# Performance work log

Measured on AMD Instinct MI355X. Metric: run time of the kernel, lower is better.

The kernel has to match this reference:

```python
"""Hybrid decoder residual block (DEPTH layers), Griffin-style parallel gated branches.

Per layer:
  h  = x + RMSNorm_post_mix( MixerBlock( RMSNorm_pre_mix(x) ) )
  out = h + RMSNorm_post_ffn( SwiGLU( RMSNorm_pre_ffn(h) ) )
MixerBlock: one combined input projection whose columns are partitioned into
  [attn q | attn k | attn v | gMLP channel projection (u,v) | gate_attn | gate_gmlp].
  Branch A: causal sliding-window (128) grouped-query attention with ALiBi and
            learned per-head attention sinks, computed in banded 128-blocks.
  Branch B: chunked (128) causal gMLP spatial gating u * (W_s LN(v) + b), one
            lower-triangular 128x128 W_s per channel group.
  Each branch is projected to D_MODEL, merged by per-channel sigmoid gates
  computed from the normalised input, then one output projection.
Inputs: x (BATCH, SEQ, D_MODEL) float32; weights stacked with a leading DEPTH axis.
Output: (BATCH, SEQ, D_MODEL).
"""
import jax, jax.numpy as jnp
from jax import lax
import numpy as np

D_MODEL = 1024
BATCH = 32
SEQ = 2048
DEPTH = 1

EPS = 1e-6
LN_EPS = 1e-5
N_Q_HEADS = 8
N_KV_HEADS = 2
HEAD_DIM = 64
Q_PER_KV = N_Q_HEADS // N_KV_HEADS
ATTN_WIDTH = N_Q_HEADS * HEAD_DIM
KV_WIDTH = N_KV_HEADS * HEAD_DIM
WINDOW = 128
BLOCK = 128
GMLP_GROUPS = 4
GMLP_GROUP_WIDTH = 128
GMLP_WIDTH = GMLP_GROUPS * GMLP_GROUP_WIDTH
CHUNK = 128
D_FF = -(-8 * D_MODEL // (3 * 256)) * 256
IN_WIDTH = ATTN_WIDTH + 2 * KV_WIDTH + 2 * GMLP_WIDTH + 2 * D_MODEL


def rms_norm(x, g):
    xf = x.astype(jnp.float32)
    y = xf * lax.rsqrt(jnp.mean(xf * xf, axis=-1, keepdims=True) + EPS)
    return (y * g.astype(jnp.float32)).astype(x.dtype)


def layer_norm(x, g, b):
    xf = x.astype(jnp.float32)
    mu = jnp.mean(xf, axis=-1, keepdims=True)
    var = jnp.mean(jnp.square(xf - mu), axis=-1, keepdims=True)
    y = (xf - mu) * lax.rsqrt(var + LN_EPS)
    return (y * g.astype(jnp.float32) + b.astype(jnp.float32)).astype(x.dtype)


def alibi_slopes(n_heads):
    return 2.0 ** (-8.0 * jnp.arange(1, n_heads + 1, dtype=jnp.float32) / n_heads)


def banded_sink_attention(q, k, v, sinks):
    """q: (B,S,HQ,HD); k,v: (B,S,HKV,HD); sinks: (HQ,). Returns (B,S,HQ*HD)."""
    B, S = q.shape[0], q.shape[1]
    nb = S // BLOCK
    qb = q.reshape(B, nb, BLOCK, N_KV_HEADS, Q_PER_KV, HEAD_DIM)
    pad = ((0, 0), (BLOCK, 0), (0, 0), (0, 0))
    kp = jnp.pad(k, pad).reshape(B, nb + 1, BLOCK, N_KV_HEADS, HEAD_DIM)
    vp = jnp.pad(v, pad).reshape(B, nb + 1, BLOCK, N_KV_HEADS, HEAD_DIM)
    kb = jnp.concatenate([kp[:, :-1], kp[:, 1:]], axis=2)
    vb = jnp.concatenate([vp[:, :-1], vp[:, 1:]], axis=2)
    scale = HEAD_DIM ** -0.5
    s = jnp.einsum('bnqhgd,bnkhd->bhgnqk', qb, kb).astype(jnp.float32) * scale
    a = jnp.arange(BLOCK)[:, None]
    j = jnp.arange(2 * BLOCK)[None, :]
    rel = BLOCK + a - j
    blk = jnp.arange(nb)[:, None, None]
    s_abs = (blk - 1) * BLOCK + j[None]
    valid = (rel[None] >= 0) & (rel[None] < WINDOW) & (s_abs >= 0)
    slopes = alibi_slopes(N_Q_HEADS).reshape(N_KV_HEADS, Q_PER_KV)
    alibi = -slopes[:, :, None, None, None] * rel.astype(jnp.float32)[None, None, None]
    logits = jnp.where(valid, s + alibi, -1e30)
    sink = sinks.astype(jnp.float32).reshape(N_KV_HEADS, Q_PER_KV)[:, :, None, None]
    m = jnp.maximum(jnp.max(logits, axis=-1), sink)
    p = jnp.exp(logits - m[..., None])
    denom = jnp.sum(p, axis=-1) + jnp.exp(sink - m)
    probs = (p / denom[..., None]).astype(v.dtype)
    o = jnp.einsum('bhgnqk,bnkhd->bnqhgd', probs, vb)
    return o.reshape(B, S, ATTN_WIDTH)


def chunked_spatial_gating(z, ln_g, ln_b, w_s, b_s):
    """z: (B,S,2*GMLP_WIDTH) after GeLU. Returns u * (W_s LN(v) + b), (B,S,GMLP_WIDTH)."""
    B, S = z.shape[0], z.shape[1]
    u, v = jnp.split(z, 2, axis=-1)
    v = layer_norm(v, ln_g, ln_b)
    nc = S // CHUNK
    vc = v.reshape(B, nc, CHUNK, GMLP_GROUPS, GMLP_GROUP_WIDTH)
    causal = jnp.tril(jnp.ones((CHUNK, CHUNK), dtype=w_s.dtype))
    w = w_s * causal[None]
    f = jnp.einsum('gts,bnsgc->bntgc', w, vc) + b_s.T[:, :, None]
    return u * f.reshape(B, S, GMLP_WIDTH)


def mixer_block(xn, w_in, attn_sinks, gmlp_ln_g, gmlp_ln_b, gmlp_w_s, gmlp_b_s,
                w_attn_branch, w_gmlp_branch, w_out):
    B, S = xn.shape[0], xn.shape[1]
    proj = jnp.einsum('bsd,de->bse', xn, w_in)
    splits = np.cumsum([ATTN_WIDTH, KV_WIDTH, KV_WIDTH, 2 * GMLP_WIDTH, D_MODEL])
    q, k, v, zg, g_a, g_b = jnp.split(proj, splits, axis=-1)
    q = q.reshape(B, S, N_Q_HEADS, HEAD_DIM)
    k = k.reshape(B, S, N_KV_HEADS, HEAD_DIM)
    v = v.reshape(B, S, N_KV_HEADS, HEAD_DIM)
    attn = banded_sink_attention(q, k, v, attn_sinks)
    gm = chunked_spatial_gating(jax.nn.gelu(zg, approximate=False),
                                gmlp_ln_g, gmlp_ln_b, gmlp_w_s, gmlp_b_s)
    br_a = jnp.einsum('bse,ed->bsd', attn, w_attn_branch)
    br_b = jnp.einsum('bse,ed->bsd', gm, w_gmlp_branch)
    merged = jax.nn.sigmoid(g_a) * br_a + jax.nn.sigmoid(g_b) * br_b
    return jnp.einsum('bsd,de->bse', merged, w_out)


def swiglu(x, w_gate, w_up, w_down):
    h = jax.nn.silu(jnp.einsum('bsd,df->bsf', x, w_gate)) * jnp.einsum('bsd,df->bsf', x, w_up)
    return jnp.einsum('bsf,fd->bsd', h, w_down)


def setup_inputs(seed: int = 0) -> dict:
    key = jax.random.key(seed)
    ks = jax.random.split(key, 20)
    f32 = jnp.float32

    def nrm(k, shape, scale):
        return jax.random.normal(k, shape, f32) * scale

    def gain(k, n):
        return 1.0 + 0.05 * jax.random.normal(k, (DEPTH, n), f32)

    return {
        "x": jax.random.normal(ks[0], (BATCH, SEQ, D_MODEL), f32),
        "norm_mix_pre": gain(ks[1], D_MODEL),
        "w_in": nrm(ks[2], (DEPTH, D_MODEL, IN_WIDTH), D_MODEL ** -0.5),
        "attn_sinks": nrm(ks[3], (DEPTH, N_Q_HEADS), 0.5),
        "gmlp_ln_g": gain(ks[4], GMLP_WIDTH),
        "gmlp_ln_b": nrm(ks[5], (DEPTH, GMLP_WIDTH), 0.02),
        "gmlp_w_s": nrm(ks[6], (DEPTH, GMLP_GROUPS, CHUNK, CHUNK), CHUNK ** -0.5),
        "gmlp_b_s": 1.0 + 0.1 * jax.random.normal(ks[7], (DEPTH, GMLP_GROUPS, CHUNK), f32),
        "w_attn_branch": nrm(ks[8], (DEPTH, ATTN_WIDTH, D_MODEL), ATTN_WIDTH ** -0.5),
        "w_gmlp_branch": nrm(ks[9], (DEPTH, GMLP_WIDTH, D_MODEL), GMLP_WIDTH ** -0.5),
        "w_out": nrm(ks[10], (DEPTH, D_MODEL, D_MODEL), D_MODEL ** -0.5),
        "norm_mix_post": gain(ks[11], D_MODEL),
        "norm_ffn_pre": gain(ks[12], D_MODEL),
        "w_ffn_gate": nrm(ks[13], (DEPTH, D_MODEL, D_FF), D_MODEL ** -0.5),
        "w_ffn_up": nrm(ks[14], (DEPTH, D_MODEL, D_FF), D_MODEL ** -0.5),
        "w_ffn_down": nrm(ks[15], (DEPTH, D_FF, D_MODEL), D_FF ** -0.5),
        "norm_ffn_post": gain(ks[16], D_MODEL),
    }


def reference(x, norm_mix_pre, w_in, attn_sinks, gmlp_ln_g, gmlp_ln_b, gmlp_w_s, gmlp_b_s,
              w_attn_branch, w_gmlp_branch, w_out, norm_mix_post, norm_ffn_pre,
              w_ffn_gate, w_ffn_up, w_ffn_down, norm_ffn_post):
    h = x
    for l in range(DEPTH):
        xn = rms_norm(h, norm_mix_pre[l])
        mix = mixer_block(xn, w_in[l], attn_sinks[l], gmlp_ln_g[l], gmlp_ln_b[l],
                          gmlp_w_s[l], gmlp_b_s[l], w_attn_branch[l], w_gmlp_branch[l], w_out[l])
        h = h + rms_norm(mix, norm_mix_post[l])
        hn = rms_norm(h, norm_ffn_pre[l])
        ff = swiglu(hn, w_ffn_gate[l], w_ffn_up[l], w_ffn_down[l])
        h = h + rms_norm(ff, norm_ffn_post[l])
    return h
```

## Files before the change

### kernel.hip

```cpp
#include <hip/hip_runtime.h>
#include <hip/hip_cooperative_groups.h>
#include <cstdio>
#include <cstdint>
namespace cg = cooperative_groups;
#ifndef MK_N_LAUNCHES
#define MK_N_LAUNCHES 1
#endif
namespace pg8 {
#define PG8_LAS __attribute__((address_space(3)))
typedef unsigned short bf16_t;
typedef short bf16x8 __attribute__((ext_vector_type(8)));
typedef float f32x4 __attribute__((ext_vector_type(4)));
typedef unsigned u32x4 __attribute__((ext_vector_type(4)));
constexpr int BM = 256, BK = 64, HALF = 128, HTB = HALF * BK * 2  , STAGE_BYTES = 8 * HTB, NXCD = 8, WGM = 8;

__host__ __device__ __forceinline__ int lds_byte(int r, int c) { const int st = (r >> 4) * 2 + (c >> 5), rr = r & 15, cc = c & 31, ob = rr * 64 + cc * 2; return st * 1024 + (ob ^ (((ob >> 9) & 1) << 5)); }
__host__ __device__ __forceinline__ void stage_rc(int b, int& R, int& C) { const int st = b / 1024, sb = b % 1024, swz = sb ^ (((sb >> 9) & 1) << 5); R = (st >> 1) * 16 + swz / 64; C = (st & 1) * 32 + (swz % 64) / 2; }
__host__ __device__ __forceinline__ int perm32(int rho) { const int n = rho >> 4, i = rho & 15; return 8 * (i >> 2) + 4 * n + (i & 3); }

struct Unit { int pm, pn; };
struct Gemm { const bf16_t* A; const bf16_t* Bt; int M, N, K; };

struct StaticOrder {
    int nM, nN, nwg, G, c;
// ... 14 lines not shown
    const f32x2 av = __builtin_elementwise_abs(v), d = av * 0.2316418882f + 1.0f;
    f32x2 t; t.x = __builtin_amdgcn_rcpf(d.x); t.y = __builtin_amdgcn_rcpf(d.y);
    f32x2 q = t * 0.5307027145f + (-0.7265760135f); q = q * t + 0.7107068705f; q = q * t + (-0.142248368f); q = q * t + 0.127414796f; q = q * t;
    const f32x2 s = (v * v) * (-0.72134752044f);
    f32x2 e; e.x = __builtin_amdgcn_exp2f(s.x); e.y = __builtin_amdgcn_exp2f(s.y);
    const f32x2 m = v * (q * e), r = v - m;
    f32x2 o; o.x = v.x < 0.f ? m.x : r.x; o.y = v.y < 0.f ? m.y : r.y; return o;
}
typedef __bf16 bf16x2_t __attribute__((ext_vector_type(2)));
__device__ __forceinline__ unsigned cvtpk(float lo, float hi) { f32x2 v = {lo, hi}; bf16x2_t b = __builtin_convertvector(v, bf16x2_t); return __builtin_bit_cast(unsigned, b); }
__device__ __forceinline__ float bflo(unsigned u) { return __uint_as_float(u << 16); }
__device__ __forceinline__ float bfhi(unsigned u) { return __uint_as_float(u & 0xffff0000u); }
__device__ __forceinline__ float sigm(float x) { return __builtin_amdgcn_rcpf(1.0f + __builtin_amdgcn_exp2f(-1.4426950408889634f * x)); }
__device__ __forceinline__ u32x4 pack8(f32x4 v0, f32x4 v1) { u32x4 w; w.x = cvtpk(v0[0], v0[1]); w.y = cvtpk(v0[2], v0[3]); w.z = cvtpk(v1[0], v1[1]); w.w = cvtpk(v1[2], v1[3]); return w; }
constexpr int PROJ_LD = 3840;
constexpr float QSCALE = 0.125f * 1.4426950408889634f;

struct EpiProj {
    static constexpr bool PERM = true, AFTER_DRAIN = false, MID = false;
    bf16_t* O;
    __device__ __forceinline__ void mid(f32x4 (&)[2][2][4][2], const Unit&, int, int, int, int) const {}
    __device__ __forceinline__ void operator()(const f32x4 (&acc)[2][2][4][2], const Unit& u, int wr, int wc, int fr, int fq) const {
        const int row0 = u.pm * BM + wr * 64 + fr, col0 = u.pn * BM + wc * 32 + 8 * fq;
        const int mode = u.pn < 3 ? 0 : (u.pn < 7 ? 1 : 2); const float sc = u.pn < 2 ? QSCALE : 1.0f;
#pragma unroll
        for (int ai = 0; ai < 2; ++ai)
#pragma unroll
            for (int m = 0; m < 4; ++m) { bf16_t* rowp = O + (size_t)(row0 + ai * HALF + m * 16) * PROJ_LD + col0;
#pragma unroll
                for (int bj = 0; bj < 2; ++bj) { f32x4 v0 = acc[ai][bj][m][0], v1 = acc[ai][bj][m][1];
                    if (mode == 1) { f32x2 a = gelu_pk((f32x2){v0[0], v0[1]}), b = gelu_pk((f32x2){v0[2], v0[3]}), c = gelu_pk((f32x2){v1[0], v1[1]}), d = gelu_pk((f32x2){v1[2], v1[3]});
                        v0 = (f32x4){a.x, a.y, b.x, b.y}; v1 = (f32x4){c.x, c.y, d.x, d.y}; }
                    else if (mode == 2) { v0 = (f32x4){sigm(v0[0]), sigm(v0[1]), sigm(v0[2]), sigm(v0[3])}; v1 = (f32x4){sigm(v1[0]), sigm(v1[1]), sigm(v1[2]), sigm(v1[3])}; }
                    else { v0 = v0 * sc; v1 = v1 * sc; }
                    *(u32x4*)(rowp + bj * HALF) = pack8(v0, v1); } }
    }
};
struct EpiMerge {
    static constexpr bool PERM = true, AFTER_DRAIN = false, MID = true;
    const bf16_t* P; bf16_t* O;
    __device__ __forceinline__ void mid(f32x4 (&acc)[2][2][4][2], const Unit& u, int wr, int wc, int fr, int fq) const {
        asm volatile("" : "+v"(fr), "+v"(fq));
        const int row0 = u.pm * BM + wr * 64 + fr, col0 = u.pn * BM + wc * 32 + 8 * fq;
#pragma unroll
        for (int ai = 0; ai < 2; ++ai)
#pragma unroll
            for (int m = 0; m < 4; ++m) { const bf16_t* rowp = P + (size_t)(row0 + ai * HALF + m * 16) * PROJ_LD + col0;
#pragma unroll
                for (int bj = 0; bj < 2; ++bj) { const u32x4 a = *(const u32x4*)(rowp + 1792 + bj * HALF), b = *(const u32x4*)(rowp + 2816 + bj * HALF);
                    f32x4 r0, r1;
                    r0[0] = bflo(a.x) * __builtin_amdgcn_rcpf(bflo(b.x)); r0[1] = bfhi(a.x) * __builtin_amdgcn_rcpf(bfhi(b.x)); r0[2] = bflo(a.y) * __builtin_amdgcn_rcpf(bflo(b.y)); r0[3] = bfhi(a.y) * __builtin_amdgcn_rcpf(bfhi(b.y));
                    r1[0] = bflo(a.z) * __builtin_amdgcn_rcpf(bflo(b.z)); r1[1] = bfhi(a.z) * __builtin_amdgcn_rcpf(bfhi(b.z)); r1[2] = bflo(a.w) * __builtin_amdgcn_rcpf(bflo(b.w)); r1[3] = bfhi(a.w) * __builtin_amdgcn_rcpf(bfhi(b.w));
                    acc[ai][bj][m][0] *= r0; acc[ai][bj][m][1] *= r1; }
                asm volatile("" ::: "memory"); }
    }
    __device__ __forceinline__ void operator()(const f32x4 (&acc)[2][2][4][2], const Unit& u, int wr, int wc, int fr, int fq) const {
        const int row0 = u.pm * BM + wr * 64 + fr, col0 = u.pn * BM + wc * 32 + 8 * fq;
#pragma unroll
        for (int ai = 0; ai < 2; ++ai)
#pragma unroll
            for (int m = 0; m < 4; ++m) { const size_t row = (size_t)(row0 + ai * HALF + m * 16); const bf16_t* rowp = P + row * PROJ_LD + col0;
#pragma unroll
                for (int bj = 0; bj < 2; ++bj) { const u32x4 b = *(const u32x4*)(rowp + 2816 + bj * HALF);
                    const f32x4 s0 = {bflo(b.x), bfhi(b.x), bflo(b.y), bfhi(b.y)}, s1 = {bflo(b.z), bfhi(b.z), bflo(b.w), bfhi(b.w)};
                    *(u32x4*)(O + row * 1024 + col0 + bj * HALF) = pack8(acc[ai][bj][m][0] * s0, acc[ai][bj][m][1] * s1); }
                asm volatile("" ::: "memory"); }
    }
};
struct EpiSsq {
    static constexpr bool PERM = true, AFTER_DRAIN = false, MID = false;
    bf16_t* O; float* ssq;
    __device__ __forceinline__ void mid(f32x4 (&)[2][2][4][2], const Unit&, int, int, int, int) const {}
    __device__ __forceinline__ void operator()(const f32x4 (&acc)[2][2][4][2], const Unit& u, int wr, int wc, int fr, int fq) const {
        const int row0 = u.pm * BM + wr * 64 + fr, col0 = u.pn * BM + wc * 32 + 8 * fq;
#pragma unroll
        for (int ai = 0; ai < 2; ++ai)
#pragma unroll
            for (int m = 0; m < 4; ++m) { const size_t row = (size_t)(row0 + ai * HALF + m * 16); float s = 0.f;
#pragma unroll
                for (int bj = 0; bj < 2; ++bj) { const f32x4 v0 = acc[ai][bj][m][0], v1 = acc[ai][bj][m][1];
                    s += (v0[0] * v0[0] + v0[1] * v0[1]) + (v0[2] * v0[2] + v0[3] * v0[3]) + (v1[0] * v1[0] + v1[1] * v1[1]) + (v1[2] * v1[2] + v1[3] * v1[3]);
                    *(u32x4*)(O + row * 1024 + col0 + bj * HALF) = pack8(v0, v1); }
                s += __shfl_xor(s, 16); s += __shfl_xor(s, 32);
                if (fq == 0) ssq[row * 16 + u.pn * 4 + wc] = s; }
    }
};
struct EpiSwiglu {
    static constexpr bool PERM = true, AFTER_DRAIN = false, MID = false;
    bf16_t* O;
    __device__ __forceinline__ void mid(f32x4 (&)[2][2][4][2], const Unit&, int, int, int, int) const {}
    __device__ __forceinline__ void operator()(const f32x4 (&acc)[2][2][4][2], const Unit& u, int wr, int wc, int fr, int fq) const {
        const int row0 = u.pm * BM + wr * 64 + fr, col0 = u.pn * HALF + wc * 32 + 8 * fq;
#pragma unroll
        for (int ai = 0; ai < 2; ++ai)
#pragma unroll
            for (int m = 0; m < 4; ++m) { const size_t row = (size_t)(row0 + ai * HALF + m * 16);
                const f32x4 g0 = acc[ai][0][m][0], g1 = acc[ai][0][m][1], u0 = acc[ai][1][m][0], u1 = acc[ai][1][m][1];
                f32x4 h0, h1;
#pragma unroll
                for (int e = 0; e < 4; ++e) { h0[e] = g0[e] * sigm(g0[e]) * u0[e]; h1[e] = g1[e] * sigm(g1[e]) * u1[e]; }
                *(u32x4*)(O + row * 2816 + col0) = pack8(h0, h1); }
    }
};
template <class Epi, class Sched, bool ALIGN_EPI = false, bool SP2 = false>
__device__ __forceinline__ void gemm_phase(PG8_LAS unsigned char* lds, const Gemm g, const Sched& S, const Epi& E) {
    const int tid = threadIdx.x, wid = __builtin_amdgcn_readfirstlane(tid >> 6), lane = tid & 63, wr = wid >> 2, wc = wid & 3, fr = lane & 15, fq = lane >> 4;
    const int K = g.K, nt = K / BK;
// ... 76 lines not shown
            PG8_LDB(B0, 1, 0); PG8_SCHED; PG8_LDA(At, 1, 0); PG8_STAGE(PG8_SA(0, 1), a2 + hstep, voffA);
            PG8_WAIT_L(8); PG8_BAR; PG8_WAIT_L(0); PG8_MMA(0, 0, At, B0); PG8_BAR; PG8_SCHED;
            PG8_LDB(B1, 1, 1); PG8_STAGE(PG8_SB(1, 0), b3, voffB);
            PG8_BAR; PG8_WAIT_L(0); PG8_MMA(0, 1, At, B1); PG8_BAR;
            PG8_LDA(At, 1, 1); PG8_STAGE(PG8_SA(1, 0), a3, voffA);
            PG8_BAR; PG8_WAIT_L(0); PG8_MMA(1, 0, At, B0); PG8_BAR; PG8_SCHED;
            PG8_STAGE(PG8_SB(1, 1), b3 + hstep, voffB);
            PG8_WAIT_V(6); PG8_BAR; PG8_MMA(1, 1, At, B1); PG8_BAR;
            }
        }
        if constexpr (ALIGN_EPI) { if (wr == 0) PG8_BAR; }
        if constexpr (!Epi::AFTER_DRAIN) { E(acc, cur, wr, wc, fr, fq); S.done(cur); }
        if (!has_next) break;
#pragma unroll
        for (int a = 0; a < 2; ++a)
#pragma unroll
            for (int b = 0; b < 2; ++b)
#pragma unroll
                for (int m = 0; m < 4; ++m)
#pragma unroll
                    for (int n = 0; n < 2; ++n) acc[a][b][m][n] = (f32x4){0.f, 0.f, 0.f, 0.f};
        cur = nxt; cA = nA; cB = nB; ++ui;
        if constexpr (ALIGN_EPI) { if (wr == 1) PG8_BAR; }
    }
    PG8_WAIT_V(0);
    if constexpr (!ALIGN_EPI) { if (wr == 0) PG8_BAR; }
    PG8_BAR;
    if constexpr (Epi::AFTER_DRAIN) { E.fused(acc, cur, wr, wc, fr, fq, lds, wid, lane); S.done(cur); }
#undef PG8_SA
#undef PG8_SB
#undef PG8_STAGE
#undef PG8_LDA
#undef PG8_LDB
#undef PG8_MMA
#undef PG8_WAIT_V
#undef PG8_WAIT_L
#undef PG8_BAR
#undef PG8_SCHED
}
}

constexpr int NWAVES = 8, NTHR = 512;
constexpr int BATCH = 32, SEQ = 2048, D = 1024, M = BATCH * SEQ;
constexpr int INW = 3840, FF = 2816;
constexpr int C_K = 512, C_V = 640, C_U = 768, C_VG = 1280;
constexpr float EPS = 1e-6f, LN_EPS = 1e-5f, LOG2E = 1.4426950408889634f;
constexpr size_t MiB = 1u << 20;
constexpr size_t WS_WIN = 0;
constexpr size_t WS_WAB = 8 * MiB;
constexpr size_t WS_WOUT = 10 * MiB;
constexpr size_t WS_WGU = 12 * MiB;
constexpr size_t WS_WD = 24 * MiB;
constexpr size_t WS_WSP = 30 * MiB;
constexpr size_t WS_SSQ1 = 31 * MiB;
constexpr size_t WS_SSQA = 32 * MiB;
constexpr size_t WS_SSQB = 36 * MiB;
constexpr size_t WS_XN = 40 * MiB;
constexpr size_t WS_AG = 168 * MiB;
constexpr size_t WS_MG = 296 * MiB;
constexpr size_t WS_PROJ = 424 * MiB;
constexpr size_t WS_END = 904 * MiB;
constexpr int LDS_BYTES = 147456;

#define GAS __attribute__((address_space(1)))
#define LAS __attribute__((address_space(3)))
typedef unsigned short bf16;
typedef unsigned v4u __attribute__((ext_vector_type(4)));
typedef unsigned v2u __attribute__((ext_vector_type(2)));
typedef float f32x4 __attribute__((ext_vector_type(4)));
typedef float f32x16 __attribute__((ext_vector_type(16)));
typedef short bf16x8 __attribute__((ext_vector_type(8)));
typedef short s16x4 __attribute__((ext_vector_type(4)));
using pg8::cvtpk; using pg8::bflo; using pg8::bfhi;
#define LDS_WAIT() asm volatile("s_waitcnt lgkmcnt(0)" ::: "memory")
__device__ __forceinline__ unsigned short f2bf(float f) { return (unsigned short)(cvtpk(f, 0.f) & 0xffffu); }
__device__ __forceinline__ float bf2f(unsigned short h) { return __uint_as_float((unsigned)h << 16); }
__device__ __forceinline__ float wave_sum(float v) {
#pragma unroll
    for (int o = 1; o < 64; o <<= 1) v += __shfl_xor(v, o);
    return v;
}
__device__ __forceinline__ int crow(int r, int hi) { return (r & 3) + 8 * (r >> 2) + 4 * hi; }

struct Frame {
    LAS unsigned char* lds;
    int tid, lane, wave, G, bid;
    const float* in[17]; float* out; unsigned char* ws;
};
__device__ __forceinline__ int rowmap(int mode, int n) { return mode == 0 ? n : (((n >> 7) << 8) + (n & 127) + (mode == 2 ? 128 : 0)); }
__device__ __forceinline__ void p0_transpose_item(const float* W, int N, bf16* WT, int ldk, int koff, int mode, LAS float* scr, int item, int lane) {
    const int nblk = N / 32, kb = item / nblk, nb = item % nblk, k0 = 64 * kb, n0 = 32 * nb;
#pragma unroll 8
    for (int i = 0; i < 32; ++i) { const int kk = 2 * i + (lane >> 5); scr[kk * 33 + (lane & 31)] = W[(size_t)(k0 + kk) * N + n0 + (lane & 31)]; }
    LDS_WAIT(); asm volatile("" ::: "memory");
    const int c = lane & 7;
#pragma unroll
    for (int j = 0; j < 4; ++j) { const int n = (lane >> 3) + 8 * j; const LAS float* s = scr + (8 * c) * 33 + n;
        v4u o; o.x = cvtpk(s[0 * 33], s[1 * 33]); o.y = cvtpk(s[2 * 33], s[3 * 33]); o.z = cvtpk(s[4 * 33], s[5 * 33]); o.w = cvtpk(s[6 * 33], s[7 * 33]);
        *(GAS v4u*)(WT + (size_t)rowmap(mode, n0 + n) * ldk + koff + k0 + 8 * c) = o; }
    LDS_WAIT(); asm volatile("" ::: "memory");
}
__device__ __forceinline__ void rms_row_to_bf16(int lane, const float* xrow, const float* g, bf16* orow) {
    const GAS f32x4* xr = (const GAS f32x4*)xrow + lane; const GAS f32x4* gr = (const GAS f32x4*)g + lane;
    f32x4 v[4]; float s = 0.f;
#pragma unroll
    for (int j = 0; j < 4; ++j) { v[j] = xr[64 * j]; s += (v[j].x * v[j].x + v[j].y * v[j].y) + (v[j].z * v[j].z + v[j].w * v[j].w); }
    const float rstd = 1.0f / sqrtf(wave_sum(s) * (1.f / D) + EPS);
    GAS v2u* o8 = (GAS v2u*)orow + lane;
#pragma unroll
    for (int j = 0; j < 4; ++j) { const f32x4 gg = gr[64 * j]; v2u w; w.x = cvtpk(v[j].x * rstd * gg.x, v[j].y * rstd * gg.y); w.y = cvtpk(v[j].z * rstd * gg.z, v[j].w * rstd * gg.w); o8[64 * j] = w; }
}
__device__ __forceinline__ void p0_prologue(Frame& F) {
    LAS float* scr = (LAS float*)(F.lds + F.wave * 16384);
    const int gw = F.bid * NWAVES + F.wave, NGW = F.G * NWAVES;
    unsigned char* ws = F.ws;
    constexpr int I_IN = (1024 / 64) * (INW / 32), I_A = (512 / 64) * (1024 / 32), I_O = (1024 / 64) * (1024 / 32), I_G = (1024 / 64) * (FF / 32), I_D = (FF / 64) * (1024 / 32);
    constexpr int NITEMS = I_IN + 2 * I_A + I_O + 2 * I_G + I_D;
    for (int it = gw; it < NITEMS; it += NGW) {
        int r = it;
        if (r < I_IN) { p0_transpose_item(F.in[2], INW, (bf16*)(ws + WS_WIN), 1024, 0, 0, scr, r, F.lane); continue; } r -= I_IN;
        if (r < I_A) { p0_transpose_item(F.in[8], 1024, (bf16*)(ws + WS_WAB), 1024, 0, 0, scr, r, F.lane); continue; } r -= I_A;
        if (r < I_A) { p0_transpose_item(F.in[9], 1024, (bf16*)(ws + WS_WAB), 1024, 512, 0, scr, r, F.lane); continue; } r -= I_A;
        if (r < I_O) { p0_transpose_item(F.in[10], 1024, (bf16*)(ws + WS_WOUT), 1024, 0, 0, scr, r, F.lane); continue; } r -= I_O;
        if (r < I_G) { p0_transpose_item(F.in[13], FF, (bf16*)(ws + WS_WGU), 1024, 0, 1, scr, r, F.lane); continue; } r -= I_G;
        if (r < I_G) { p0_transpose_item(F.in[14], FF, (bf16*)(ws + WS_WGU), 1024, 0, 2, scr, r, F.lane); continue; } r -= I_G;
        p0_transpose_item(F.in[15], 1024, (bf16*)(ws + WS_WD), FF, 0, 0, scr, r, F.lane);
    }
    { const float* wsrc = F.in[6]; bf16* wdst = (bf16*)(ws + WS_WSP);
      for (int i = gw * 64 + F.lane; i < 4 * 128 * 128; i += NGW * 64) { const int t = (i >> 7) & 127, s = i & 127; wdst[i] = f2bf(s <= t ? wsrc[i] : 0.f); } }
    bf16* XN = (bf16*)(ws + WS_XN);
    for (int m = gw; m < M; m += NGW) rms_row_to_bf16(F.lane, F.in[0] + (size_t)m * D, F.in[1], XN + (size_t)m * D);
}
constexpr int KS_ROW = 144, VT_ROW = 260  , KS_BYTES = 256 * KS_ROW;
__device__ __forceinline__ void attn_unit(Frame& F, const bf16* PROJ, bf16* AG, const float* sinks, int unit) {
    const int tid = F.tid, lane = F.lane, wave = F.wave, lq = lane & 31, hi = lane >> 5;
    const int kvh = unit & 1, n = (unit >> 1) & 15, b = unit >> 5;
    const long T0 = (long)b * SEQ + n * 128;
    LAS unsigned char* Ks = F.lds; LAS unsigned short* VT = (LAS unsigned short*)(F.lds + KS_BYTES);
    const int jstart = (n == 0) ? 128 : 0;
#pragma unroll
    for (int it = 0; it < 4; ++it) { const int id = it * NTHR + tid, key = id >> 3, ch = id & 7;
        if (key >= jstart) { const bf16* src = PROJ + (T0 - 128 + key) * INW + C_K + kvh * 64 + ch * 8;
            const v4u kv = *(const GAS v4u*)src, vv = *(const GAS v4u*)(src + 128);
            *(LAS v4u*)(Ks + key * KS_ROW + ch * 16) = kv;
            LAS unsigned short* vt = VT + (ch * 8) * VT_ROW + key;
            vt[0 * VT_ROW] = (unsigned short)(vv.x & 0xffffu); vt[1 * VT_ROW] = (unsigned short)(vv.x >> 16);
            vt[2 * VT_ROW] = (unsigned short)(vv.y & 0xffffu); vt[3 * VT_ROW] = (unsigned short)(vv.y >> 16);
            vt[4 * VT_ROW] = (unsigned short)(vv.z & 0xffffu); vt[5 * VT_ROW] = (unsigned short)(vv.z >> 16);
            vt[6 * VT_ROW] = (unsigned short)(vv.w & 0xffffu); vt[7 * VT_ROW] = (unsigned short)(vv.w >> 16); } }
    __syncthreads();
#pragma unroll 1
    for (int pass = 0; pass < 2; ++pass) {
        int lqo = lq; asm volatile("" : "+v"(lqo));
        const int g = pass * 2 + (wave >> 2), wq = wave & 3, hq = kvh * 4 + g;
        const float slope2 = __builtin_amdgcn_exp2f(-(float)(hq + 1)) * LOG2E, sink2 = sinks[hq] * LOG2E;
        const bf16* qp = PROJ + (T0 + 32 * wq + lq) * INW + hq * 64 + 8 * hi;
        bf16x8 qf[4];
#pragma unroll
        for (int ds = 0; ds < 4; ++ds) qf[ds] = *(const GAS bf16x8*)(qp + 16 * ds);
        f32x16 S[5];
#pragma unroll
        for (int i = 0; i < 5; ++i) { const int kt = wq + i; const bool skip = (n == 0 && kt < 4);
#pragma unroll
            for (int r = 0; r < 16; ++r) S[i][r] = 0.f;
            if (!skip) {
#pragma unroll
                for (int ds = 0; ds < 4; ++ds) { const bf16x8 kf = *(const LAS bf16x8*)(Ks + (32 * kt + lq) * KS_ROW + (16 * ds + 8 * hi) * 2);
                    S[i] = __builtin_amdgcn_mfma_f32_32x32x16_bf16(kf, qf[ds], S[i], 0, 0, 0); } }
            __builtin_amdgcn_sched_barrier(0); }
        float mx = sink2;
#pragma unroll
        for (int i = 0; i < 5; ++i) { const bool skip = (n == 0 && wq + i < 4);
#pragma unroll
            for (int r = 0; r < 16; ++r) { const int rel = 128 - 32 * i + lqo - crow(r, hi);
                const bool valid = !skip && (i == 0 ? rel <= 127 : (i == 4 ? rel >= 0 : true));
                const float lg = valid ? S[i][r] - slope2 * (float)rel : -1e30f; S[i][r] = lg; mx = fmaxf(mx, lg); } }
        mx = fmaxf(mx, __shfl_xor(mx, 32));
        float sum = 0.f;
#pragma unroll
        for (int i = 0; i < 5; ++i)
#pragma unroll
            for (int r = 0; r < 16; ++r) { const float p = __builtin_amdgcn_exp2f(S[i][r] - mx); S[i][r] = p; sum += p; }
        sum += __shfl_xor(sum, 32); sum += __builtin_amdgcn_exp2f(sink2 - mx);
        const float inv = 1.0f / sum;
// ... 24 lines not shown
}
constexpr int GV_ROW = 132;
__device__ __forceinline__ void gmlp_unit(Frame& F, const bf16* PROJ, bf16* AG, const float* ln_g, const float* ln_b, const bf16* WSP, const float* b_s, int unit) {
    const int lane = F.lane, wave = F.wave, lq = lane & 31, hi = lane >> 5;
    const int n = unit & 15, b = unit >> 4; const long T0 = (long)b * SEQ + n * 128;
    LAS unsigned short* VT = (LAS unsigned short*)F.lds;
    float gch[8], bch[8];
#pragma unroll
    for (int i = 0; i < 8; ++i) { gch[i] = ln_g[lane + 64 * i]; bch[i] = ln_b[lane + 64 * i]; }
#pragma unroll 2
    for (int tk = 0; tk < 16; ++tk) { const int s = 16 * wave + tk; const bf16* vp = PROJ + (T0 + s) * INW + C_VG + lane;
        float x[8]; float sm = 0.f;
#pragma unroll
        for (int i = 0; i < 8; ++i) { x[i] = bf2f(vp[64 * i]); sm += x[i]; }
        const float mean = wave_sum(sm) * (1.f / 512.f); float q = 0.f;
#pragma unroll
        for (int i = 0; i < 8; ++i) { x[i] -= mean; q += x[i] * x[i]; }
        const float rstd = 1.0f / sqrtf(wave_sum(q) * (1.f / 512.f) + LN_EPS);
#pragma unroll
        for (int i = 0; i < 8; ++i) VT[(lane + 64 * i) * GV_ROW + s] = f2bf(x[i] * rstd * gch[i] + bch[i]); }
    __syncthreads();
    const int g = wave >> 1, cb = g * 128 + 64 * (wave & 1);
    f32x16 acc[2][4];
#pragma unroll
    for (int mt = 0; mt < 2; ++mt)
#pragma unroll
        for (int nt = 0; nt < 4; ++nt)
#pragma unroll
            for (int r = 0; r < 16; ++r) acc[mt][nt][r] = 0.f;
    const bf16* wg = WSP + (size_t)g * 128 * 128 + (size_t)lq * 128 + 8 * hi;
#pragma unroll 1
    for (int ks = 0; ks < 8; ++ks) {
        bf16x8 af[2];
#pragma unroll
        for (int mt = 0; mt < 2; ++mt) { const LAS unsigned short* ap = VT + (cb + 32 * mt + lq) * GV_ROW + 16 * ks + 8 * hi;
            const s16x4 lo = *(const LAS s16x4*)ap, h8 = *(const LAS s16x4*)(ap + 4); af[mt] = __builtin_shufflevector(lo, h8, 0, 1, 2, 3, 4, 5, 6, 7); }
#pragma unroll
        for (int nt = 0; nt < 4; ++nt) if (ks < 2 * (nt + 1)) { const bf16x8 bfr = *(const GAS bf16x8*)(wg + (size_t)(32 * nt) * 128 + 16 * ks);
#pragma unroll
            for (int mt = 0; mt < 2; ++mt) acc[mt][nt] = __builtin_amdgcn_mfma_f32_32x32x16_bf16(af[mt], bfr, acc[mt][nt], 0, 0, 0); }
    }
#pragma unroll
    for (int nt = 0; nt < 4; ++nt) { const int t = 32 * nt + lq; const float bias = b_s[g * 128 + t];
        const bf16* up = PROJ + (T0 + t) * INW + C_U + cb + 4 * hi; bf16* op = AG + (T0 + t) * 1024 + 512 + cb + 4 * hi;
#pragma unroll
        for (int mt = 0; mt < 2; ++mt)
#pragma unroll
            for (int j = 0; j < 4; ++j) { const v2u uu = *(const GAS v2u*)(up + 32 * mt + 8 * j);
                v2u w; w.x = cvtpk(bflo(uu.x) * (acc[mt][nt][4 * j] + bias), bfhi(uu.x) * (acc[mt][nt][4 * j + 1] + bias));
                w.y = cvtpk(bflo(uu.y) * (acc[mt][nt][4 * j + 2] + bias), bfhi(uu.y) * (acc[mt][nt][4 * j + 3] + bias));
                *(GAS v2u*)(op + 32 * mt + 8 * j) = w; } }
    __syncthreads();
}
__device__ __forceinline__ void e1_row(int lane, const float* xrow, const bf16* mixrow, const float* ssq, const float* gpost, const float* gpre, float* hrow, bf16* hnrow) {
    float t = (lane < 16) ? ssq[lane] : 0.f; t = wave_sum(t);
    const float rstd = 1.0f / sqrtf(t * (1.f / D) + EPS);
    f32x4 h[2][2]; float s = 0.f;
#pragma unroll
    for (int j = 0; j < 2; ++j) { const int c = 8 * lane + 512 * j; const v4u mv = *(const GAS v4u*)(mixrow + c);
        const f32x4 x0 = *(const GAS f32x4*)(xrow + c), x1 = *(const GAS f32x4*)(xrow + c + 4), g0 = *(const GAS f32x4*)(gpost + c), g1 = *(const GAS f32x4*)(gpost + c + 4);
        const f32x4 m0 = {bflo(mv.x), bfhi(mv.x), bflo(mv.y), bfhi(mv.y)}, m1 = {bflo(mv.z), bfhi(mv.z), bflo(mv.w), bfhi(mv.w)};
        h[j][0] = x0 + m0 * rstd * g0; h[j][1] = x1 + m1 * rstd * g1;
        *(GAS f32x4*)(hrow + c) = h[j][0]; *(GAS f32x4*)(hrow + c + 4) = h[j][1];
#pragma unroll
        for (int e = 0; e < 4; ++e) s += h[j][0][e] * h[j][0][e] + h[j][1][e] * h[j][1][e]; }
    const float r2 = 1.0f / sqrtf(wave_sum(s) * (1.f / D) + EPS);
#pragma unroll
    for (int j = 0; j < 2; ++j) { const int c = 8 * lane + 512 * j; const f32x4 g0 = *(const GAS f32x4*)(gpre + c), g1 = *(const GAS f32x4*)(gpre + c + 4);
        *(GAS v4u*)(hnrow + c) = pg8::pack8(h[j][0] * r2 * g0, h[j][1] * r2 * g1); }
}
__device__ __forceinline__ void e2_row(int lane, const bf16* ffrow, const float* ssq, const float* gpost, float* hrow) {
    float t = (lane < 16) ? ssq[lane] : 0.f; t = wave_sum(t);
    const float rstd = 1.0f / sqrtf(t * (1.f / D) + EPS);
#pragma unroll
    for (int j = 0; j < 2; ++j) { const int c = 8 * lane + 512 * j; const v4u mv = *(const GAS v4u*)(ffrow + c);
        const f32x4 x0 = *(const GAS f32x4*)(hrow + c), x1 = *(const GAS f32x4*)(hrow + c + 4), g0 = *(const GAS f32x4*)(gpost + c), g1 = *(const GAS f32x4*)(gpost + c + 4);
        const f32x4 m0 = {bflo(mv.x), bfhi(mv.x), bflo(mv.y), bfhi(mv.y)}, m1 = {bflo(mv.z), bfhi(mv.z), bflo(mv.w), bfhi(mv.w)};
        *(GAS f32x4*)(hrow + c) = x0 + m0 * rstd * g0; *(GAS f32x4*)(hrow + c + 4) = x1 + m1 * rstd * g1; }
}
constexpr int N_PHASES = 9;
struct Args { const float* in[17]; float* out; unsigned char* ws; int ph_lo, ph_hi; };
__global__ void __launch_bounds__(NTHR, 2) fwd_megakernel(Args args) {
    extern __shared__ __attribute__((aligned(16))) unsigned char lds[];
    cg::grid_group grid = cg::this_grid();
    Frame F;
    F.lds = (LAS unsigned char*)lds;
    F.tid = threadIdx.x; F.lane = F.tid & 63; F.wave = __builtin_amdgcn_readfirstlane(F.tid >> 6);
    F.G = gridDim.x; F.bid = blockIdx.x;
#pragma unroll
    for (int i = 0; i < 17; ++i) F.in[i] = args.in[i];
    F.out = args.out; F.ws = args.ws;
    unsigned char* ws = args.ws;
    const int lo = args.ph_lo, hi = args.ph_hi;
    bf16* W_IN = (bf16*)(ws + WS_WIN); bf16* W_AB = (bf16*)(ws + WS_WAB); bf16* W_OUT = (bf16*)(ws + WS_WOUT); bf16* W_GU = (bf16*)(ws + WS_WGU); bf16* W_D = (bf16*)(ws + WS_WD); bf16* W_SP = (bf16*)(ws + WS_WSP);
    float* SSQA = (float*)(ws + WS_SSQA); float* SSQB = (float*)(ws + WS_SSQB);
    bf16* XN = (bf16*)(ws + WS_XN); bf16* AG = (bf16*)(ws + WS_AG); bf16* MG = (bf16*)(ws + WS_MG); bf16* PROJ = (bf16*)(ws + WS_PROJ);
    bf16* MIX = AG; bf16* FFO = MG; bf16* HB = PROJ; bf16* HN = XN;
#define IN(k) (lo <= (k) && (k) < hi)
#define SEAM(k) do { if (IN(k) && IN((k) + 1)) grid.sync(); else __syncthreads(); } while (0)

    if (IN(0)) { p0_prologue(F); }
    SEAM(0);
    if (IN(1)) { pg8::Gemm g{XN, W_IN, M, INW, D}; pg8::StaticOrder S; S.init(M, INW, F.G, F.bid); pg8::EpiProj E{PROJ};
        pg8::gemm_phase<pg8::EpiProj, pg8::StaticOrder, true, true>(F.lds, g, S, E); }
    SEAM(1);
    if (IN(2)) {
        for (int u = F.bid; u < BATCH * 16 * 2; u += F.G) attn_unit(F, PROJ, AG, F.in[3], u);
        for (int u = F.bid; u < BATCH * 16; u += F.G) gmlp_unit(F, PROJ, AG, F.in[4], F.in[5], W_SP, F.in[7], u);
    }
    SEAM(2);
    if (IN(3)) { pg8::Gemm g{AG, W_AB, M, D, D}; pg8::StaticOrder S; S.init(M, D, F.G, F.bid); pg8::EpiMerge E{PROJ, MG};
        pg8::gemm_phase<pg8::EpiMerge, pg8::StaticOrder, true, true>(F.lds, g, S, E); }
    SEAM(3);
    if (IN(4)) { pg8::Gemm g{MG, W_OUT, M, D, D}; pg8::StaticOrder S; S.init(M, D, F.G, F.bid); pg8::EpiSsq E{MIX, SSQA};
        pg8::gemm_phase<pg8::EpiSsq, pg8::StaticOrder, true, true>(F.lds, g, S, E); }
    SEAM(4);
    if (IN(5)) { const int gw = F.bid * NWAVES + F.wave, NGW = F.G * NWAVES;
        for (int m = gw; m < M; m += NGW) e1_row(F.lane, F.in[0] + (size_t)m * D, MIX + (size_t)m * D, SSQA + (size_t)m * 16, F.in[11], F.in[12], F.out + (size_t)m * D, HN + (size_t)m * D); }
    SEAM(5);
    if (IN(6)) { pg8::Gemm g{HN, W_GU, M, 2 * FF, D}; pg8::StaticOrder S; S.init(M, 2 * FF, F.G, F.bid); pg8::EpiSwiglu E{HB};
        pg8::gemm_phase<pg8::EpiSwiglu, pg8::StaticOrder, true, true>(F.lds, g, S, E); }
    SEAM(6);
    if (IN(7)) { pg8::Gemm g{HB, W_D, M, D, FF}; pg8::StaticOrder S; S.init(M, D, F.G, F.bid); pg8::EpiSsq E{FFO, SSQB};
        pg8::gemm_phase<pg8::EpiSsq, pg8::StaticOrder, true, true>(F.lds, g, S, E); }
    SEAM(7);
    if (IN(8)) { const int gw = F.bid * NWAVES + F.wave, NGW = F.G * NWAVES;
        for (int m = gw; m < M; m += NGW) e2_row(F.lane, FFO + (size_t)m * D, SSQB + (size_t)m * 16, F.in[16], F.out + (size_t)m * D); }
#undef IN
#undef SEAM
}

extern "C" void kernel_launch(void* const* d_in, const int* in_sizes, int n_in, void* d_out, int out_size, void* d_ws, size_t ws_size, hipStream_t stream) {
    static int grid = 0;
    if (grid == 0) {
        if (n_in != 17 || out_size != M * D || ws_size < WS_END) { fprintf(stderr, "kernel_launch: unexpected problem: n_in %d out %d ws %zu\n", n_in, out_size, ws_size); grid = -1; return; }
        int dev = 0, cus = 0, per_cu = 0;
        (void)hipGetDevice(&dev); (void)hipDeviceGetAttribute(&cus, hipDeviceAttributeMultiprocessorCount, dev);
        if (hipFuncSetAttribute((const void*)fwd_megakernel, hipFuncAttributeMaxDynamicSharedMemorySize, LDS_BYTES) != hipSuccess) fprintf(stderr, "kernel_launch: hipFuncSetAttribute failed\n");
        if (hipOccupancyMaxActiveBlocksPerMultiprocessor(&per_cu, (const void*)fwd_megakernel, NTHR, LDS_BYTES) != hipSuccess || per_cu < 1) { fprintf(stderr, "kernel_launch: occupancy query says %d\n", per_cu); per_cu = 1; }
        (void)hipGetLastError();
        grid = cus * per_cu;
        fprintf(stderr, "kernel_launch: grid %d (cus %d x %d)\n", grid, cus, per_cu);
    }
    if (grid < 0) return;
    Args a{};
    for (int i = 0; i < 17; ++i) a.in[i] = (const float*)d_in[i];
    a.out = (float*)d_out; a.ws = (unsigned char*)d_ws;
#if MK_N_LAUNCHES == 1
    a.ph_lo = 0; a.ph_hi = N_PHASES;
    void* kargs[] = {&a};
    hipError_t e = hipLaunchCooperativeKernel((const void*)fwd_megakernel, dim3(grid), dim3(NTHR), kargs, LDS_BYTES, stream);
    if (e != hipSuccess) fprintf(stderr, "kernel_launch: cooperative launch failed: %s (grid %d)\n", hipGetErrorString(e), grid);
#else
    for (int k = 0; k < N_PHASES; ++k) { a.ph_lo = k; a.ph_hi = k + 1;
        hipLaunchKernelGGL(fwd_megakernel, dim3(grid), dim3(NTHR), LDS_BYTES, stream, a);
        const hipError_t le = hipPeekAtLastError(); if (le != hipSuccess) { fprintf(stderr, "kernel_launch: launch %d failed: %s\n", k, hipGetErrorName(le)); break; } }
#endif
}
```

Baseline: 2.454 ms.

## Fold pre-norm gain into W_in and keep residual stream in bf16

Folds the pre-mixer RMSNorm gain into the transposed input-projection weights, so the prologue writes the unscaled normalized x plus a per-row rstd. Phase 5 then rebuilds x from XN and that rstd instead of re-reading fp32 x. The intermediate residual h is stored as bf16 in a new workspace region rather than fp32 in the output buffer, which cuts HBM traffic in the two elementwise epilogue phases. The risks are extra rounding, since x is recovered from bf16 and h is stored in bf16, and a small scheduling-barrier tweak in the merge epilogue.

```diff
diff --git a/kernel.hip b/kernel.hip
--- a/kernel.hip
+++ b/kernel.hip
@@ -90,7 +90,7 @@
                     r0[0] = bflo(a.x) * __builtin_amdgcn_rcpf(bflo(b.x)); r0[1] = bfhi(a.x) * __builtin_amdgcn_rcpf(bfhi(b.x)); r0[2] = bflo(a.y) * __builtin_amdgcn_rcpf(bflo(b.y)); r0[3] = bfhi(a.y) * __builtin_amdgcn_rcpf(bfhi(b.y));
                     r1[0] = bflo(a.z) * __builtin_amdgcn_rcpf(bflo(b.z)); r1[1] = bfhi(a.z) * __builtin_amdgcn_rcpf(bfhi(b.z)); r1[2] = bflo(a.w) * __builtin_amdgcn_rcpf(bflo(b.w)); r1[3] = bfhi(a.w) * __builtin_amdgcn_rcpf(bfhi(b.w));
                     acc[ai][bj][m][0] *= r0; acc[ai][bj][m][1] *= r1; }
-                asm volatile("" ::: "memory"); }
+                if (m & 1) asm volatile("" ::: "memory"); }
     }
     __device__ __forceinline__ void operator()(const f32x4 (&acc)[2][2][4][2], const Unit& u, int wr, int wc, int fr, int fq) const {
         const int row0 = u.pm * BM + wr * 64 + fr, col0 = u.pn * BM + wc * 32 + 8 * fq;
@@ -273,13 +273,14 @@
 constexpr size_t WS_WGU = 12 * MiB;
 constexpr size_t WS_WD = 24 * MiB;
 constexpr size_t WS_WSP = 30 * MiB;
-constexpr size_t WS_SSQ1 = 31 * MiB;
+constexpr size_t WS_RSTD = 31 * MiB;
 constexpr size_t WS_SSQA = 32 * MiB;
 constexpr size_t WS_SSQB = 36 * MiB;
 constexpr size_t WS_XN = 40 * MiB;
 constexpr size_t WS_AG = 168 * MiB;
 constexpr size_t WS_MG = 296 * MiB;
 constexpr size_t WS_PROJ = 424 * MiB;
+constexpr size_t WS_HB16 = WS_PROJ + 352 * MiB;
 constexpr size_t WS_END = 904 * MiB;
 constexpr int LDS_BYTES = 147456;
 
@@ -309,10 +310,10 @@
     const float* in[17]; float* out; unsigned char* ws;
 };
 __device__ __forceinline__ int rowmap(int mode, int n) { return mode == 0 ? n : (((n >> 7) << 8) + (n & 127) + (mode == 2 ? 128 : 0)); }
-__device__ __forceinline__ void p0_transpose_item(const float* W, int N, bf16* WT, int ldk, int koff, int mode, LAS float* scr, int item, int lane) {
+__device__ __forceinline__ void p0_transpose_item(const float* W, int N, bf16* WT, int ldk, int koff, int mode, LAS float* scr, int item, int lane, const float* kscale = nullptr) {
     const int nblk = N / 32, kb = item / nblk, nb = item % nblk, k0 = 64 * kb, n0 = 32 * nb;
 #pragma unroll 8
-    for (int i = 0; i < 32; ++i) { const int kk = 2 * i + (lane >> 5); scr[kk * 33 + (lane & 31)] = W[(size_t)(k0 + kk) * N + n0 + (lane & 31)]; }
+    for (int i = 0; i < 32; ++i) { const int kk = 2 * i + (lane >> 5); float w = W[(size_t)(k0 + kk) * N + n0 + (lane & 31)]; if (kscale) w *= kscale[k0 + kk]; scr[kk * 33 + (lane & 31)] = w; }
     LDS_WAIT(); asm volatile("" ::: "memory");
     const int c = lane & 7;
 #pragma unroll
@@ -321,15 +322,16 @@
         *(GAS v4u*)(WT + (size_t)rowmap(mode, n0 + n) * ldk + koff + k0 + 8 * c) = o; }
     LDS_WAIT(); asm volatile("" ::: "memory");
 }
-__device__ __forceinline__ void rms_row_to_bf16(int lane, const float* xrow, const float* g, bf16* orow) {
-    const GAS f32x4* xr = (const GAS f32x4*)xrow + lane; const GAS f32x4* gr = (const GAS f32x4*)g + lane;
+__device__ __forceinline__ void rms_row_to_bf16(int lane, const float* xrow, float* rstd_out, bf16* orow) {
+    const GAS f32x4* xr = (const GAS f32x4*)xrow + lane;
     f32x4 v[4]; float s = 0.f;
 #pragma unroll
     for (int j = 0; j < 4; ++j) { v[j] = xr[64 * j]; s += (v[j].x * v[j].x + v[j].y * v[j].y) + (v[j].z * v[j].z + v[j].w * v[j].w); }
     const float rstd = 1.0f / sqrtf(wave_sum(s) * (1.f / D) + EPS);
+    if (lane == 0) *rstd_out = rstd;
     GAS v2u* o8 = (GAS v2u*)orow + lane;
 #pragma unroll
-    for (int j = 0; j < 4; ++j) { const f32x4 gg = gr[64 * j]; v2u w; w.x = cvtpk(v[j].x * rstd * gg.x, v[j].y * rstd * gg.y); w.y = cvtpk(v[j].z * rstd * gg.z, v[j].w * rstd * gg.w); o8[64 * j] = w; }
+    for (int j = 0; j < 4; ++j) { v2u w; w.x = cvtpk(v[j].x * rstd, v[j].y * rstd); w.y = cvtpk(v[j].z * rstd, v[j].w * rstd); o8[64 * j] = w; }
 }
 __device__ __forceinline__ void p0_prologue(Frame& F) {
     LAS float* scr = (LAS float*)(F.lds + F.wave * 16384);
@@ -339,7 +341,7 @@
     constexpr int NITEMS = I_IN + 2 * I_A + I_O + 2 * I_G + I_D;
     for (int it = gw; it < NITEMS; it += NGW) {
         int r = it;
-        if (r < I_IN) { p0_transpose_item(F.in[2], INW, (bf16*)(ws + WS_WIN), 1024, 0, 0, scr, r, F.lane); continue; } r -= I_IN;
+        if (r < I_IN) { p0_transpose_item(F.in[2], INW, (bf16*)(ws + WS_WIN), 1024, 0, 0, scr, r, F.lane, F.in[1]); continue; } r -= I_IN;
         if (r < I_A) { p0_transpose_item(F.in[8], 1024, (bf16*)(ws + WS_WAB), 1024, 0, 0, scr, r, F.lane); continue; } r -= I_A;
         if (r < I_A) { p0_transpose_item(F.in[9], 1024, (bf16*)(ws + WS_WAB), 1024, 512, 0, scr, r, F.lane); continue; } r -= I_A;
         if (r < I_O) { p0_transpose_item(F.in[10], 1024, (bf16*)(ws + WS_WOUT), 1024, 0, 0, scr, r, F.lane); continue; } r -= I_O;
@@ -350,7 +352,8 @@
     { const float* wsrc = F.in[6]; bf16* wdst = (bf16*)(ws + WS_WSP);
       for (int i = gw * 64 + F.lane; i < 4 * 128 * 128; i += NGW * 64) { const int t = (i >> 7) & 127, s = i & 127; wdst[i] = f2bf(s <= t ? wsrc[i] : 0.f); } }
     bf16* XN = (bf16*)(ws + WS_XN);
-    for (int m = gw; m < M; m += NGW) rms_row_to_bf16(F.lane, F.in[0] + (size_t)m * D, F.in[1], XN + (size_t)m * D);
+    float* RSTD = (float*)(ws + WS_RSTD);
+    for (int m = gw; m < M; m += NGW) rms_row_to_bf16(F.lane, F.in[0] + (size_t)m * D, RSTD + m, XN + (size_t)m * D);
 }
 constexpr int KS_ROW = 144, VT_ROW = 260  , KS_BYTES = 256 * KS_ROW;
 __device__ __forceinline__ void attn_unit(Frame& F, const bf16* PROJ, bf16* AG, const float* sinks, int unit) {
@@ -481,31 +484,32 @@
                 *(GAS v2u*)(op + 32 * mt + 8 * j) = w; } }
     __syncthreads();
 }
-__device__ __forceinline__ void e1_row(int lane, const float* xrow, const bf16* mixrow, const float* ssq, const float* gpost, const float* gpre, float* hrow, bf16* hnrow) {
+__device__ __forceinline__ void unpack8(const v4u mv, f32x4& a, f32x4& b) { a = (f32x4){bflo(mv.x), bfhi(mv.x), bflo(mv.y), bfhi(mv.y)}; b = (f32x4){bflo(mv.z), bfhi(mv.z), bflo(mv.w), bfhi(mv.w)}; }
+__device__ __forceinline__ void e1_row(int lane, bf16* xbrow, float rstd_x, const bf16* mixrow, const float* ssq, const float* gpost, const float* gpre, bf16* hrow) {
+    float t = (lane < 16) ? ssq[lane] : 0.f; t = wave_sum(t);
+    const float rstd = 1.0f / sqrtf(t * (1.f / D) + EPS), rx = 1.0f / rstd_x;
+    f32x4 h[2][2]; float s = 0.f;
+#pragma unroll
+    for (int j = 0; j < 2; ++j) { const int c = 8 * lane + 512 * j; const v4u mv = *(const GAS v4u*)(mixrow + c), xv = *(const GAS v4u*)(xbrow + c);
+        const f32x4 g0 = *(const GAS f32x4*)(gpost + c), g1 = *(const GAS f32x4*)(gpost + c + 4);
+        f32x4 m0, m1, x0, x1; unpack8(mv, m0, m1); unpack8(xv, x0, x1);
+        h[j][0] = x0 * rx + m0 * rstd * g0; h[j][1] = x1 * rx + m1 * rstd * g1;
+        *(GAS v4u*)(hrow + c) = pg8::pack8(h[j][0], h[j][1]);
+#pragma unroll
+        for (int e = 0; e < 4; ++e) s += h[j][0][e] * h[j][0][e] + h[j][1][e] * h[j][1][e]; }
+    const float r2 = 1.0f / sqrtf(wave_sum(s) * (1.f / D) + EPS);
+#pragma unroll
+    for (int j = 0; j < 2; ++j) { const int c = 8 * lane + 512 * j; const f32x4 g0 = *(const GAS f32x4*)(gpre + c), g1 = *(const GAS f32x4*)(gpre + c + 4);
+        *(GAS v4u*)(xbrow + c) = pg8::pack8(h[j][0] * r2 * g0, h[j][1] * r2 * g1); }
+}
+__device__ __forceinline__ void e2_row(int lane, const bf16* ffrow, const float* ssq, const float* gpost, const bf16* hrow, float* orow) {
     float t = (lane < 16) ? ssq[lane] : 0.f; t = wave_sum(t);
     const float rstd = 1.0f / sqrtf(t * (1.f / D) + EPS);
-    f32x4 h[2][2]; float s = 0.f;
-#pragma unroll
-    for (int j = 0; j < 2; ++j) { const int c = 8 * lane + 512 * j; const v4u mv = *(const GAS v4u*)(mixrow + c);
-        const f32x4 x0 = *(const GAS f32x4*)(xrow + c), x1 = *(const GAS f32x4*)(xrow + c + 4), g0 = *(const GAS f32x4*)(gpost + c), g1 = *(const GAS f32x4*)(gpost + c + 4);
-        const f32x4 m0 = {bflo(mv.x), bfhi(mv.x), bflo(mv.y), bfhi(mv.y)}, m1 = {bflo(mv.z), bfhi(mv.z), bflo(mv.w), bfhi(mv.w)};
-        h[j][0] = x0 + m0 * rstd * g0; h[j][1] = x1 + m1 * rstd * g1;
-        *(GAS f32x4*)(hrow + c) = h[j][0]; *(GAS f32x4*)(hrow + c + 4) = h[j][1];
-#pragma unroll
-        for (int e = 0; e < 4; ++e) s += h[j][0][e] * h[j][0][e] + h[j][1][e] * h[j][1][e]; }
-    const float r2 = 1.0f / sqrtf(wave_sum(s) * (1.f / D) + EPS);
-#pragma unroll
-    for (int j = 0; j < 2; ++j) { const int c = 8 * lane + 512 * j; const f32x4 g0 = *(const GAS f32x4*)(gpre + c), g1 = *(const GAS f32x4*)(gpre + c + 4);
-        *(GAS v4u*)(hnrow + c) = pg8::pack8(h[j][0] * r2 * g0, h[j][1] * r2 * g1); }
-}
-__device__ __forceinline__ void e2_row(int lane, const bf16* ffrow, const float* ssq, const float* gpost, float* hrow) {
-    float t = (lane < 16) ? ssq[lane] : 0.f; t = wave_sum(t);
-    const float rstd = 1.0f / sqrtf(t * (1.f / D) + EPS);
-#pragma unroll
-    for (int j = 0; j < 2; ++j) { const int c = 8 * lane + 512 * j; const v4u mv = *(const GAS v4u*)(ffrow + c);
-        const f32x4 x0 = *(const GAS f32x4*)(hrow + c), x1 = *(const GAS f32x4*)(hrow + c + 4), g0 = *(const GAS f32x4*)(gpost + c), g1 = *(const GAS f32x4*)(gpost + c + 4);
-        const f32x4 m0 = {bflo(mv.x), bfhi(mv.x), bflo(mv.y), bfhi(mv.y)}, m1 = {bflo(mv.z), bfhi(mv.z), bflo(mv.w), bfhi(mv.w)};
-        *(GAS f32x4*)(hrow + c) = x0 + m0 * rstd * g0; *(GAS f32x4*)(hrow + c + 4) = x1 + m1 * rstd * g1; }
+#pragma unroll
+    for (int j = 0; j < 2; ++j) { const int c = 8 * lane + 512 * j; const v4u mv = *(const GAS v4u*)(ffrow + c), hv = *(const GAS v4u*)(hrow + c);
+        const f32x4 g0 = *(const GAS f32x4*)(gpost + c), g1 = *(const GAS f32x4*)(gpost + c + 4);
+        f32x4 m0, m1, x0, x1; unpack8(mv, m0, m1); unpack8(hv, x0, x1);
+        *(GAS f32x4*)(orow + c) = x0 + m0 * rstd * g0; *(GAS f32x4*)(orow + c + 4) = x1 + m1 * rstd * g1; }
 }
 constexpr int N_PHASES = 9;
 struct Args { const float* in[17]; float* out; unsigned char* ws; int ph_lo, ph_hi; };
@@ -524,7 +528,7 @@
     bf16* W_IN = (bf16*)(ws + WS_WIN); bf16* W_AB = (bf16*)(ws + WS_WAB); bf16* W_OUT = (bf16*)(ws + WS_WOUT); bf16* W_GU = (bf16*)(ws + WS_WGU); bf16* W_D = (bf16*)(ws + WS_WD); bf16* W_SP = (bf16*)(ws + WS_WSP);
     float* SSQA = (float*)(ws + WS_SSQA); float* SSQB = (float*)(ws + WS_SSQB);
     bf16* XN = (bf16*)(ws + WS_XN); bf16* AG = (bf16*)(ws + WS_AG); bf16* MG = (bf16*)(ws + WS_MG); bf16* PROJ = (bf16*)(ws + WS_PROJ);
-    bf16* MIX = AG; bf16* FFO = MG; bf16* HB = PROJ; bf16* HN = XN;
+    bf16* MIX = AG; bf16* FFO = MG; bf16* HB = PROJ; bf16* HN = XN; bf16* HB16 = (bf16*)(ws + WS_HB16);
 #define IN(k) (lo <= (k) && (k) < hi)
 #define SEAM(k) do { if (IN(k) && IN((k) + 1)) grid.sync(); else __syncthreads(); } while (0)
 
@@ -545,7 +549,8 @@
         pg8::gemm_phase<pg8::EpiSsq, pg8::StaticOrder, true, true>(F.lds, g, S, E); }
     SEAM(4);
     if (IN(5)) { const int gw = F.bid * NWAVES + F.wave, NGW = F.G * NWAVES;
-        for (int m = gw; m < M; m += NGW) e1_row(F.lane, F.in[0] + (size_t)m * D, MIX + (size_t)m * D, SSQA + (size_t)m * 16, F.in[11], F.in[12], F.out + (size_t)m * D, HN + (size_t)m * D); }
+        const float* RSTD = (const float*)(ws + WS_RSTD);
+        for (int m = gw; m < M; m += NGW) e1_row(F.lane, HN + (size_t)m * D, RSTD[m], MIX + (size_t)m * D, SSQA + (size_t)m * 16, F.in[11], F.in[12], HB16 + (size_t)m * D); }
     SEAM(5);
     if (IN(6)) { pg8::Gemm g{HN, W_GU, M, 2 * FF, D}; pg8::StaticOrder S; S.init(M, 2 * FF, F.G, F.bid); pg8::EpiSwiglu E{HB};
         pg8::gemm_phase<pg8::EpiSwiglu, pg8::StaticOrder, true, true>(F.lds, g, S, E); }
@@ -554,7 +559,7 @@
         pg8::gemm_phase<pg8::EpiSsq, pg8::StaticOrder, true, true>(F.lds, g, S, E); }
     SEAM(7);
     if (IN(8)) { const int gw = F.bid * NWAVES + F.wave, NGW = F.G * NWAVES;
-        for (int m = gw; m < M; m += NGW) e2_row(F.lane, FFO + (size_t)m * D, SSQB + (size_t)m * 16, F.in[16], F.out + (size_t)m * D); }
+        for (int m = gw; m < M; m += NGW) e2_row(F.lane, FFO + (size_t)m * D, SSQB + (size_t)m * 16, F.in[16], HB16 + (size_t)m * D, F.out + (size_t)m * D); }
 #undef IN
 #undef SEAM
 }
```

Measured after the change: 2.407 ms. Within noise of the previous version (-1.9%).
